# Kernel tuning notes

Hardware: AMD Instinct MI355X
Metric: run time of the kernel (lower is better)

The kernel has to match this reference:

```python
"""Hybrid decoder block (1 layer): macaron SwiGLU -> parallel [sliding-window GQA with sinks + T5 relative bias | HGRN2 gated linear recurrence] merged by per-channel sigmoid gates -> macaron SwiGLU -> gated per-layer input embedding -> final RMSNorm.

Inputs:  x (BATCH, SEQ, D_MODEL) float32, p (DEPTH, BATCH, SEQ, PLE_DIM) float32, plus parameters.
Output:  (BATCH, SEQ, D_MODEL).
All token mixing is causal (position t reads positions <= t).
"""
import jax, jax.numpy as jnp
from jax import lax
import numpy as np

D_MODEL = 1024
BATCH = 32
SEQ = 2048
DEPTH = 1

HEAD_DIM = 64
N_Q_HEADS = 8
N_KV_HEADS = 2
WINDOW = 128
ATT_BLOCK = 128
N_BUCKETS = 32
MAX_DISTANCE = 128
REC_HEADS = 4
REC_KEY_DIM = 128
REC_VAL_DIM = 128
REC_CHUNK = 64
D_FF = 2816
PLE_DIM = 256
EPS = 1e-6

ATT_Q_W = N_Q_HEADS * HEAD_DIM
ATT_KV_W = N_KV_HEADS * HEAD_DIM
REC_K_W = REC_HEADS * REC_KEY_DIM
REC_V_W = REC_HEADS * REC_VAL_DIM
IN_W = ATT_Q_W + 2 * ATT_KV_W + 2 * REC_K_W + 2 * REC_V_W + 2 * D_MODEL


def _split_points():
    widths = [ATT_Q_W, ATT_KV_W, ATT_KV_W, REC_K_W, REC_K_W, REC_V_W, REC_V_W, D_MODEL]
    return [int(v) for v in np.cumsum(widths)]


def rms_norm(x, g):
    xf = x.astype(jnp.float32)
    y = xf * lax.rsqrt(jnp.mean(xf * xf, axis=-1, keepdims=True) + EPS)
    return (y * g.astype(jnp.float32)).astype(x.dtype)


def swiglu(x, w_in, w_out):
    gate, up = jnp.split(x @ w_in, 2, axis=-1)
    return (jax.nn.silu(gate) * up) @ w_out


def t5_band_buckets():
    """Static causal T5 buckets and distances for the banded layout: query qi of block n
    against keys kj of blocks [n-1, n]; distance = (ATT_BLOCK + qi) - kj. Shapes [blk, 2*blk]."""
    qi = np.arange(ATT_BLOCK)[:, None] + ATT_BLOCK
    kj = np.arange(2 * ATT_BLOCK)[None, :]
    dist = qi - kj
    n = np.maximum(dist, 0)
    max_exact = N_BUCKETS // 2
    large = max_exact + (np.log(np.maximum(n, 1) / max_exact)
                         / np.log(MAX_DISTANCE / max_exact)
                         * (N_BUCKETS - max_exact)).astype(np.int32)
    large = np.minimum(large, N_BUCKETS - 1)
    bucket = np.where(n < max_exact, n, large).astype(np.int32)
    return bucket, dist.astype(np.int32)


def sliding_window_attention(q, k, v, rel_table, sinks):
    """q [B,S,Hq,dh], k/v [B,S,Hkv,dh], rel_table [N_BUCKETS,Hq], sinks [Hq] -> [B,S,Hq*dh]."""
    B, S = q.shape[0], q.shape[1]
    nb = S // ATT_BLOCK
    G = N_Q_HEADS // N_KV_HEADS
    qb = q.reshape(B, nb, ATT_BLOCK, N_KV_HEADS, G, HEAD_DIM)

    def band(t):
        t = t.reshape(B, nb, ATT_BLOCK, N_KV_HEADS, HEAD_DIM)
        prev = jnp.pad(t, ((0, 0), (1, 0), (0, 0), (0, 0), (0, 0)))[:, :-1]
        return jnp.concatenate([prev, t], axis=2)

    kb, vb = band(k), band(v)
    s = jnp.einsum('bnqhgd,bnkhd->bnhgqk', qb, kb).astype(jnp.float32) * (HEAD_DIM ** -0.5)
    bucket, dist = t5_band_buckets()
    bias = rel_table.astype(jnp.float32)[bucket]
    bias = bias.transpose(2, 0, 1).reshape(N_KV_HEADS, G, ATT_BLOCK, 2 * ATT_BLOCK)
    key_pos = (jnp.arange(nb)[:, None, None] * ATT_BLOCK - ATT_BLOCK
               + jnp.arange(2 * ATT_BLOCK)[None, None, :])
    dist_j = jnp.asarray(dist)[None]
    valid = (dist_j >= 0) & (dist_j < WINDOW) & (key_pos >= 0)
    s = jnp.where(valid[None, :, None, None], s + bias, -jnp.inf)
    sink = sinks.astype(jnp.float32).reshape(N_KV_HEADS, G, 1, 1)
    m = jnp.maximum(jnp.max(s, axis=-1, keepdims=True), sink)
    e = jnp.exp(s - m)
    probs = e / (jnp.sum(e, axis=-1, keepdims=True) + jnp.exp(sink - m))
    o = jnp.einsum('bnhgqk,bnkhd->bnqhgd', probs.astype(v.dtype), vb)
    return o.reshape(B, S, ATT_Q_W)


def hgrn2_recurrence(q, f_logit, i, lb):
    """HGRN2: f = lb + (1-lb)*sigmoid(f_logit); S_t = diag(f_t) S_{t-1} + (1-f_t) i_t^T; o_t = S_t^T q_t.
    q, f_logit [B,S,H,dk], i [B,S,H,dv], lb [H*dk]. Chunkwise over REC_CHUNK positions."""
    B, S = q.shape[0], q.shape[1]
    nc = S // REC_CHUNK
    lbf = lb.astype(jnp.float32).reshape(REC_HEADS, REC_KEY_DIM)
    f = lbf + (1.0 - lbf) * jax.nn.sigmoid(f_logit.astype(jnp.float32))
    log_f = jnp.log(f)
    k = 1.0 - f

    def to_chunks(t):
        return t.reshape(B, nc, REC_CHUNK, REC_HEADS, t.shape[-1]).transpose(1, 0, 3, 2, 4)

    qc = to_chunks(q.astype(jnp.float32))
    kc = to_chunks(k)
    vc = to_chunks(i.astype(jnp.float32))
    gc = to_chunks(log_f)
    causal = jnp.tril(jnp.ones((REC_CHUNK, REC_CHUNK), dtype=bool))[:, :, None]

    def step(state, inp):
        qt, kt, vt, gt = inp
        b = jnp.cumsum(gt, axis=2)
        diff = b[:, :, :, None, :] - b[:, :, None, :, :]
        decay = jnp.exp(jnp.where(causal, diff, -jnp.inf))
        attn = jnp.einsum('bhtd,bhsd,bhtsd->bhts', qt, kt, decay)
        o = (jnp.einsum('bhts,bhsv->bhtv', attn, vt)
             + jnp.einsum('bhtd,bhdv->bhtv', qt * jnp.exp(b), state))
        b_last = b[:, :, -1:, :]
        new_state = (jnp.exp(b_last[:, :, 0, :])[..., None] * state
                     + jnp.einsum('bhsd,bhsv->bhdv', kt * jnp.exp(b_last - b), vt))
        return new_state, o

    s0 = jnp.zeros((B, REC_HEADS, REC_KEY_DIM, REC_VAL_DIM), jnp.float32)
    _, o = lax.scan(step, s0, (qc, kc, vc, gc))
    return o.transpose(1, 0, 3, 2, 4).reshape(B, S, REC_HEADS, REC_VAL_DIM).astype(q.dtype)


def setup_inputs(seed: int = 0) -> dict:
    key = jax.random.key(seed)
    ks = jax.random.split(key, 24)
    f32 = jnp.float32

    def nrm(k, shape, scale):
        return jax.random.normal(k, shape, f32) * scale

    def gain(k, shape):
        return 1.0 + 0.05 * jax.random.normal(k, shape, f32)

    return {
        "x": nrm(ks[0], (BATCH, SEQ, D_MODEL), 1.0),
        "p": nrm(ks[1], (DEPTH, BATCH, SEQ, PLE_DIM), 1.0),
        "rel_bias": nrm(ks[2], (N_BUCKETS, N_Q_HEADS), 0.5),
        "lb_param": nrm(ks[3], (DEPTH + 1, REC_K_W), 1.0),
        "norm_ffn1": gain(ks[4], (DEPTH, D_MODEL)),
        "w_ffn1_in": nrm(ks[5], (DEPTH, D_MODEL, 2 * D_FF), D_MODEL ** -0.5),
        "w_ffn1_out": nrm(ks[6], (DEPTH, D_FF, D_MODEL), D_FF ** -0.5),
        "norm_mix": gain(ks[7], (DEPTH, D_MODEL)),
        "w_in": nrm(ks[8], (DEPTH, D_MODEL, IN_W), D_MODEL ** -0.5),
        "attn_sinks": nrm(ks[9], (DEPTH, N_Q_HEADS), 1.0),
        "rec_norm": gain(ks[10], (DEPTH, REC_VAL_DIM)),
        "w_att_proj": nrm(ks[11], (DEPTH, ATT_Q_W, D_MODEL), ATT_Q_W ** -0.5),
        "w_rec_proj": nrm(ks[12], (DEPTH, REC_V_W, D_MODEL), REC_V_W ** -0.5),
        "w_out": nrm(ks[13], (DEPTH, D_MODEL, D_MODEL), D_MODEL ** -0.5),
        "norm_ffn2": gain(ks[14], (DEPTH, D_MODEL)),
        "w_ffn2_in": nrm(ks[15], (DEPTH, D_MODEL, 2 * D_FF), D_MODEL ** -0.5),
        "w_ffn2_out": nrm(ks[16], (DEPTH, D_FF, D_MODEL), D_FF ** -0.5),
        "norm_ple": gain(ks[17], (DEPTH, D_MODEL)),
        "w_ple_gate": nrm(ks[18], (DEPTH, D_MODEL, D_MODEL), D_MODEL ** -0.5),
        "w_ple_proj": nrm(ks[19], (DEPTH, PLE_DIM, D_MODEL), PLE_DIM ** -0.5),
        "norm_final": gain(ks[20], (D_MODEL,)),
    }


def reference(x, p, rel_bias, lb_param, norm_ffn1, w_ffn1_in, w_ffn1_out, norm_mix, w_in,
              attn_sinks, rec_norm, w_att_proj, w_rec_proj, w_out, norm_ffn2, w_ffn2_in,
              w_ffn2_out, norm_ple, w_ple_gate, w_ple_proj, norm_final):
    B, S = x.shape[0], x.shape[1]
    lower_bounds = jnp.cumsum(jax.nn.softmax(lb_param.astype(jnp.float32), axis=0), axis=0)
    splits = _split_points()
    h = x
    for layer in range(DEPTH):
        h = h + 0.5 * swiglu(rms_norm(h, norm_ffn1[layer]), w_ffn1_in[layer], w_ffn1_out[layer])

        u = rms_norm(h, norm_mix[layer])
        proj = u @ w_in[layer]
        aq, ak, av, rq, rf, ri, rg, ga, gb = jnp.split(proj, splits, axis=-1)

        att = sliding_window_attention(
            aq.reshape(B, S, N_Q_HEADS, HEAD_DIM),
            ak.reshape(B, S, N_KV_HEADS, HEAD_DIM),
            av.reshape(B, S, N_KV_HEADS, HEAD_DIM),
            rel_bias, attn_sinks[layer])

        rec = hgrn2_recurrence(
            rq.reshape(B, S, REC_HEADS, REC_KEY_DIM),
            rf.reshape(B, S, REC_HEADS, REC_KEY_DIM),
            ri.reshape(B, S, REC_HEADS, REC_VAL_DIM),
            lower_bounds[layer])
        rec = rms_norm(rec, rec_norm[layer]).reshape(B, S, REC_V_W) * jax.nn.sigmoid(rg)

        y_a = att @ w_att_proj[layer]
        y_b = rec @ w_rec_proj[layer]
        merged = jax.nn.sigmoid(ga) * y_a + jax.nn.sigmoid(gb) * y_b
        h = h + merged @ w_out[layer]

        h = h + 0.5 * swiglu(rms_norm(h, norm_ffn2[layer]), w_ffn2_in[layer], w_ffn2_out[layer])

        gate = jax.nn.sigmoid(rms_norm(h, norm_ple[layer]) @ w_ple_gate[layer])
        h = h + gate * (p[layer] @ w_ple_proj[layer])
    return rms_norm(h, norm_final)
```

## Files before the change

kernel.hip:

```cpp
#include <hip/hip_runtime.h>
#include <hip/hip_cooperative_groups.h>
#include <cstdio>
#include <cstdint>
namespace cg = cooperative_groups;
namespace pg8 {
#define PG8_LAS __attribute__((address_space(3)))
typedef unsigned short bf16_t;
typedef short bf16x8 __attribute__((ext_vector_type(8)));
typedef float f32x4 __attribute__((ext_vector_type(4)));
typedef unsigned u32x4 __attribute__((ext_vector_type(4)));
constexpr int BM = 256, BK = 64, HALF = 128, HTB = HALF * BK * 2  , STAGE_BYTES = 8 * HTB, NXCD = 8, WGM = 8;

__host__ __device__ __forceinline__ int lds_byte(int r, int c) { const int st = (r >> 4) * 2 + (c >> 5), rr = r & 15, cc = c & 31, ob = rr * 64 + cc * 2; return st * 1024 + (ob ^ (((ob >> 9) & 1) << 5)); }
__host__ __device__ __forceinline__ void stage_rc(int b, int& R, int& C) { const int st = b / 1024, sb = b % 1024, swz = sb ^ (((sb >> 9) & 1) << 5); R = (st >> 1) * 16 + swz / 64; C = (st & 1) * 32 + (swz % 64) / 2; }
__host__ __device__ __forceinline__ int perm32(int rho) { const int n = rho >> 4, i = rho & 15; return 8 * (i >> 2) + 4 * n + (i & 3); }

struct Unit { int pm, pn; };
struct Gemm { const bf16_t* A; const bf16_t* Bt; int M, N, K; };

struct StaticOrder {
    int nM, nN, nwg, G, c;
    __host__ __device__ void init(int M, int N, int G_, int c_) { nM = M / BM; nN = N / BM; nwg = nM * nN; G = G_; c = c_; }
    __host__ __device__ bool next(int i, Unit& u) const {
        const long L = (long)i * G + c; if (L >= nwg) return false;
// ... 32 lines not shown
                unsigned ww[4];
#pragma unroll
                for (int n = 0; n < 2; ++n) {
                    const f32x4 ag = acc[ai][0][m][n], au = acc[ai][1][m][n];
                    const f32x4 t = ag * nrl;
                    f32x4 e; e[0] = __builtin_amdgcn_exp2f(t[0]); e[1] = __builtin_amdgcn_exp2f(t[1]); e[2] = __builtin_amdgcn_exp2f(t[2]); e[3] = __builtin_amdgcn_exp2f(t[3]);
                    const f32x4 d = e + 1.0f;
                    f32x4 r; r[0] = __builtin_amdgcn_rcpf(d[0]); r[1] = __builtin_amdgcn_rcpf(d[1]); r[2] = __builtin_amdgcn_rcpf(d[2]); r[3] = __builtin_amdgcn_rcpf(d[3]);
                    const f32x4 a = (ag * au) * (r * rsq2);
                    ww[2 * n] = cvt_pk_bf16(a[0], a[1]); ww[2 * n + 1] = cvt_pk_bf16(a[2], a[3]);
                }
                u32x4 w; w.x = ww[0]; w.y = ww[1]; w.z = ww[2]; w.w = ww[3];
                *(u32x4*)(O + (size_t)row * 2816 + col0) = w;
            }
    }
};

#define UNPK8(V_, lo4, hi4) do { const u32x4 v__ = (V_); lo4 = (f32x4){bflo(v__.x), bfhi(v__.x), bflo(v__.y), bfhi(v__.y)}; hi4 = (f32x4){bflo(v__.z), bfhi(v__.z), bflo(v__.w), bfhi(v__.w)}; } while (0)
#define SUMSQ8(a, b) (((a)[0] * (a)[0] + (a)[1] * (a)[1]) + ((a)[2] * (a)[2] + (a)[3] * (a)[3]) + ((b)[0] * (b)[0] + (b)[1] * (b)[1]) + ((b)[2] * (b)[2] + (b)[3] * (b)[3]))
template <bool BASE_F32> struct EpiRes {
    static constexpr bool PERM = true, AFTER_DRAIN = false, ROWSTAT = false;
    const float* base; bf16_t* hb; float* ssout; float alpha;
    __device__ __forceinline__ void operator()(const f32x4 (&acc)[2][2][4][2], const Unit& u, int wr, int wc, int fr, int fq, const PG8_LAS float* rs, PG8_LAS float* xch, int tid) const {
        const int row0 = u.pm * BM + wr * 64 + fr, col0 = u.pn * BM + wc * 32 + 8 * fq;
        if constexpr (!BASE_F32) {
            u32x4 pw[2][4][2];
#pragma unroll
            for (int ai = 0; ai < 2; ++ai)
#pragma unroll
                for (int m = 0; m < 4; ++m)
#pragma unroll
                    for (int bj = 0; bj < 2; ++bj) pw[ai][m][bj] = *(const u32x4*)(hb + (size_t)(row0 + ai * HALF + m * 16) * 1024 + col0 + bj * HALF);
#pragma unroll
            for (int ai = 0; ai < 2; ++ai)
#pragma unroll
                for (int m = 0; m < 4; ++m) {
                    const int row = row0 + ai * HALF + m * 16; float s = 0.f;
#pragma unroll
                    for (int bj = 0; bj < 2; ++bj) {
                        const size_t off = (size_t)row * 1024 + col0 + bj * HALF;
                        f32x4 b0, b1; UNPK8(pw[ai][m][bj], b0, b1);
                        const f32x4 o0 = b0 + acc[ai][bj][m][0] * alpha, o1 = b1 + acc[ai][bj][m][1] * alpha;
                        u32x4 w; w.x = cvt_pk_bf16(o0[0], o0[1]); w.y = cvt_pk_bf16(o0[2], o0[3]); w.z = cvt_pk_bf16(o1[0], o1[1]); w.w = cvt_pk_bf16(o1[2], o1[3]);
                        *(u32x4*)(hb + off) = w;
                        s += SUMSQ8(o0, o1);
                    }
                    s += __shfl_xor(s, 16); s += __shfl_xor(s, 32);
                    if (fq == 0) xch[(row - u.pm * BM) * 4 + wc] = s;
                }
        } else {
            f32x4 pb[2][2][2][2];
#define ER_LOAD(slot, g) do { _Pragma("unroll") for (int mm = 0; mm < 2; ++mm) _Pragma("unroll") for (int bj = 0; bj < 2; ++bj) { \
                const size_t off_ = (size_t)(row0 + ((g) >> 1) * HALF + (2 * ((g) & 1) + mm) * 16) * 1024 + col0 + bj * HALF; \
                pb[slot][mm][bj][0] = *(const f32x4*)(base + off_); pb[slot][mm][bj][1] = *(const f32x4*)(base + off_ + 4); } } while (0)
            ER_LOAD(0, 0);
#pragma unroll
            for (int g = 0; g < 4; ++g) {
                if (g + 1 < 4) ER_LOAD((g + 1) & 1, g + 1);
#pragma unroll
                for (int mm = 0; mm < 2; ++mm) {
                    const int ai = g >> 1, m = 2 * (g & 1) + mm; const int row = row0 + ai * HALF + m * 16; float s = 0.f;
#pragma unroll
                    for (int bj = 0; bj < 2; ++bj) {
                        const size_t off = (size_t)row * 1024 + col0 + bj * HALF;
                        const f32x4 o0 = pb[g & 1][mm][bj][0] + acc[ai][bj][m][0] * alpha, o1 = pb[g & 1][mm][bj][1] + acc[ai][bj][m][1] * alpha;
                        u32x4 w; w.x = cvt_pk_bf16(o0[0], o0[1]); w.y = cvt_pk_bf16(o0[2], o0[3]); w.z = cvt_pk_bf16(o1[0], o1[1]); w.w = cvt_pk_bf16(o1[2], o1[3]);
                        *(u32x4*)(hb + off) = w;
                        s += SUMSQ8(o0, o1);
                    }
                    s += __shfl_xor(s, 16); s += __shfl_xor(s, 32);
                    if (fq == 0) xch[(row - u.pm * BM) * 4 + wc] = s;
                }
            }
#undef ER_LOAD
        }
        asm volatile("s_waitcnt lgkmcnt(0)\n\ts_barrier" ::: "memory");
        if (tid < BM) { const f32x4 q4 = *(const PG8_LAS f32x4*)(xch + tid * 4); ssout[((size_t)u.pm * BM + tid) * 4 + u.pn] = (q4[0] + q4[1]) + (q4[2] + q4[3]); }
    }
};

struct EpiWin {
    static constexpr bool PERM = true, AFTER_DRAIN = false, ROWSTAT = true;
    const float* ss; const float* lbp; bf16_t *Q, *Kb, *VT, *RQ, *RG, *RIT, *SG, *GA, *GB;
    __device__ __forceinline__ void operator()(const f32x4 (&acc)[2][2][4][2], const Unit& u, int wr, int wc, int fr, int fq, const PG8_LAS float* rs, PG8_LAS float* xch, int tid) const {
        const int pn = u.pn, row0 = u.pm * BM + wr * 64 + fr, cl = wc * 32 + 8 * fq;
        int kind = 0; float scale = 1.f; bf16_t* dst = Q; int pitch = 512, cbase = 0; int trw = 0;
        if (pn < 2) { dst = Q; cbase = pn * 256; scale = 0.125f; }
        else if (pn == 2) { dst = Kb; pitch = 128; cbase = 0; }
        else if (pn < 5) { dst = RQ; cbase = (pn - 3) * 256; }
        else if (pn < 7) { dst = RG; cbase = (pn - 5) * 256; kind = 1; }
        else if (pn < 9) { dst = RIT; cbase = (pn - 7) * 256; trw = 512; }
        else if (pn < 11) { dst = SG; cbase = (pn - 9) * 256; kind = 2; }
        else if (pn < 15) { dst = GA; pitch = 1024; cbase = (pn - 11) * 256; kind = 2; }
        else { dst = GB; pitch = 1024; cbase = (pn - 15) * 256; kind = 2; }
        f32x4 lb[2][2];
#pragma unroll
        for (int bj = 0; bj < 2; ++bj)
#pragma unroll
            for (int n = 0; n < 2; ++n) lb[bj][n] = (f32x4){0.f, 0.f, 0.f, 0.f};
        if (kind == 1) {
#pragma unroll
            for (int bj = 0; bj < 2; ++bj)
#pragma unroll
                for (int n = 0; n < 2; ++n) {
                    const int c = cbase + bj * HALF + cl + 4 * n;
                    const f32x4 p0 = *(const f32x4*)(lbp + c), p1 = *(const f32x4*)(lbp + 512 + c);
#pragma unroll
                    for (int j = 0; j < 4; ++j) lb[bj][n][j] = sigm(p0[j] - p1[j]);
                }
        }
        float rv[2][4];
#pragma unroll
        for (int ai = 0; ai < 2; ++ai)
#pragma unroll
            for (int m = 0; m < 4; ++m) { const f32x4 q4 = *(const PG8_LAS f32x4*)(rs + (ai * HALF + wr * 64 + m * 16 + fr) * 4); rv[ai][m] = (q4[0] + q4[1]) + (q4[2] + q4[3]); }
        PG8_LAS unsigned short* tsw = (PG8_LAS unsigned short*)xch + (wr * 4 + wc) * 1280;
#pragma unroll
        for (int ai = 0; ai < 2; ++ai)
#pragma unroll
            for (int mp = 0; mp < 2; ++mp)
#pragma unroll
                for (int bj = 0; bj < 2; ++bj) {
                    const bool tr = (trw != 0) || (pn == 2 && bj == 1);
#pragma unroll
                    for (int m2 = 0; m2 < 2; ++m2) {
                        const int m = 2 * mp + m2; const int row = row0 + ai * HALF + m * 16;
                        const float rinv = __builtin_amdgcn_rsqf(rv[ai][m] * (1.0f / 1024.0f) + RMS_EPS);
                        f32x4 v[2];
#pragma unroll
                        for (int n = 0; n < 2; ++n) {
                            v[n] = acc[ai][bj][m][n] * rinv;
                            if (kind == 0) v[n] = v[n] * scale;
                            else {
#pragma unroll
                                for (int j = 0; j < 4; ++j) v[n][j] = sigm(v[n][j]);
                                if (kind == 1) {
#pragma unroll
                                    for (int j = 0; j < 4; ++j) v[n][j] = __builtin_amdgcn_logf(lb[bj][n][j] + (1.0f - lb[bj][n][j]) * v[n][j]) * 0.69314718056f;
                                }
                            }
                        }
                        if (!tr) {
                            u32x4 w; w.x = cvt_pk_bf16(v[0][0], v[0][1]); w.y = cvt_pk_bf16(v[0][2], v[0][3]); w.z = cvt_pk_bf16(v[1][0], v[1][1]); w.w = cvt_pk_bf16(v[1][2], v[1][3]);
                            *(u32x4*)(dst + (size_t)row * pitch + cbase + bj * HALF + cl) = w;
                        } else {
#pragma unroll
                            for (int n = 0; n < 2; ++n)
#pragma unroll
                                for (int j = 0; j < 4; ++j) tsw[(8 * fq + 4 * n + j) * 40 + m2 * 16 + fr] = (unsigned short)(cvt_pk_bf16(v[n][j], v[n][j]) & 0xffffu);
                        }
                    }
                    if (tr) {
                        const int lane = fq * 16 + fr, col = lane >> 1, half = lane & 1;
                        const u32x4 t0 = *(const PG8_LAS u32x4*)(tsw + col * 40 + half * 16), t1 = *(const PG8_LAS u32x4*)(tsw + col * 40 + half * 16 + 8);
                        bf16_t* tb = (pn == 2) ? VT : RIT; const int cw = (pn == 2) ? 128 : 512; const int c0 = ((pn == 2) ? 0 : cbase + bj * HALF) + wc * 32 + col;
                        const int rowg = u.pm * BM + ai * HALF + wr * 64 + mp * 32 + half * 16;
                        bf16_t* p = tb + (((size_t)((rowg >> 11) * cw + c0)) << 11) + (rowg & 2047);
                        *(u32x4*)p = t0; *(u32x4*)(p + 8) = t1;
                    }
                }
    }
};

template <bool ADD> struct EpiGate {
    static constexpr bool PERM = true, AFTER_DRAIN = false, ROWSTAT = false;
    const bf16_t* gate; bf16_t* MG;
    __device__ __forceinline__ void operator()(const f32x4 (&acc)[2][2][4][2], const Unit& u, int wr, int wc, int fr, int fq, const PG8_LAS float* rs, PG8_LAS float* xch, int tid) const {
        const int row0 = u.pm * BM + wr * 64 + fr, col0 = u.pn * BM + wc * 32 + 8 * fq;
        u32x4 gwb[2][2][2], pwb[2][2][2];
#define EG_LOAD(slot, g) do { _Pragma("unroll") for (int mm = 0; mm < 2; ++mm) _Pragma("unroll") for (int bj = 0; bj < 2; ++bj) { \
            const size_t off_ = (size_t)(row0 + ((g) >> 1) * HALF + (2 * ((g) & 1) + mm) * 16) * 1024 + col0 + bj * HALF; \
            gwb[slot][mm][bj] = *(const u32x4*)(gate + off_); if (ADD) pwb[slot][mm][bj] = *(const u32x4*)(MG + off_); } } while (0)
        EG_LOAD(0, 0);
#pragma unroll
        for (int g = 0; g < 4; ++g) {
            if (g + 1 < 4) EG_LOAD((g + 1) & 1, g + 1);
#pragma unroll
            for (int mm = 0; mm < 2; ++mm) {
                const int ai = g >> 1, m = 2 * (g & 1) + mm; const int row = row0 + ai * HALF + m * 16;
#pragma unroll
                for (int bj = 0; bj < 2; ++bj) {
                    const size_t off = (size_t)row * 1024 + col0 + bj * HALF;
                    f32x4 g0, g1; UNPK8(gwb[g & 1][mm][bj], g0, g1);
                    f32x4 o0 = g0 * acc[ai][bj][m][0], o1 = g1 * acc[ai][bj][m][1];
                    if (ADD) { f32x4 p0, p1; UNPK8(pwb[g & 1][mm][bj], p0, p1); o0 += p0; o1 += p1; }
                    u32x4 w; w.x = cvt_pk_bf16(o0[0], o0[1]); w.y = cvt_pk_bf16(o0[2], o0[3]); w.z = cvt_pk_bf16(o1[0], o1[1]); w.w = cvt_pk_bf16(o1[2], o1[3]);
                    *(u32x4*)(MG + off) = w;
                }
            }
        }
#undef EG_LOAD
    }
};

struct EpiStoreBf16 {
    static constexpr bool PERM = true, AFTER_DRAIN = false, ROWSTAT = false;
    bf16_t* T;
    __device__ __forceinline__ void operator()(const f32x4 (&acc)[2][2][4][2], const Unit& u, int wr, int wc, int fr, int fq, const PG8_LAS float* rs, PG8_LAS float* xch, int tid) const {
        const int row0 = u.pm * BM + wr * 64 + fr, col0 = u.pn * BM + wc * 32 + 8 * fq;
#pragma unroll
        for (int ai = 0; ai < 2; ++ai)
#pragma unroll
            for (int m = 0; m < 4; ++m) {
                const int row = row0 + ai * HALF + m * 16;
#pragma unroll
                for (int bj = 0; bj < 2; ++bj) {
                    const size_t off = (size_t)row * 1024 + col0 + bj * HALF;
                    const f32x4 a0 = acc[ai][bj][m][0], a1 = acc[ai][bj][m][1];
                    u32x4 w; w.x = cvt_pk_bf16(a0[0], a0[1]); w.y = cvt_pk_bf16(a0[2], a0[3]); w.z = cvt_pk_bf16(a1[0], a1[1]); w.w = cvt_pk_bf16(a1[2], a1[3]);
                    *(u32x4*)(T + off) = w;
                }
            }
    }
// ... 120 lines not shown
            PG8_LDB(B0, 0, 0); PG8_SCHED; PG8_LDA(At, 0, 0); PG8_STAGE(PG8_SA(1, 1), a1 + hstep, voffA);
            PG8_WAIT_L(8); PG8_BAR; PG8_WAIT_L(0); PG8_MMA(0, 0, At, B0); PG8_BAR; PG8_SCHED;
            PG8_LDB(B1, 0, 1); PG8_STAGE(PG8_SB(0, 0), b2, voffB);
            PG8_BAR; PG8_WAIT_L(0); PG8_MMA(0, 1, At, B1); PG8_BAR;
            PG8_LDA(At, 0, 1); PG8_STAGE(PG8_SA(0, 0), a2, voffA);
            PG8_BAR; PG8_WAIT_L(0); PG8_MMA(1, 0, At, B0); PG8_BAR; PG8_SCHED;
            PG8_STAGE(PG8_SB(0, 1), b2 + hstep, voffB);
            PG8_WAIT_V(6); PG8_BAR; PG8_MMA(1, 1, At, B1); PG8_BAR;
            PG8_LDB(B0, 1, 0); PG8_SCHED; PG8_LDA(At, 1, 0); PG8_STAGE(PG8_SA(0, 1), a2 + hstep, voffA);
            PG8_WAIT_L(8); PG8_BAR; PG8_WAIT_L(0); PG8_MMA(0, 0, At, B0); PG8_BAR; PG8_SCHED;
            PG8_LDB(B1, 1, 1); PG8_STAGE(PG8_SB(1, 0), b3, voffB);
            PG8_BAR; PG8_WAIT_L(0); PG8_MMA(0, 1, At, B1); PG8_BAR;
            PG8_LDA(At, 1, 1); PG8_STAGE(PG8_SA(1, 0), a3, voffA);
            PG8_BAR; PG8_WAIT_L(0); PG8_MMA(1, 0, At, B0); PG8_BAR; PG8_SCHED;
            PG8_STAGE(PG8_SB(1, 1), b3 + hstep, voffB);
            PG8_WAIT_V(6); PG8_BAR; PG8_MMA(1, 1, At, B1); PG8_BAR;
            }
        }
        if constexpr (ALIGN_EPI) { if (wr == 0) PG8_BAR; }
        if constexpr (!Epi::AFTER_DRAIN) { int t2_ = threadIdx.x; asm volatile("" : "+v"(t2_)); const int l2_ = t2_ & 63, w2_ = __builtin_amdgcn_readfirstlane(t2_ >> 6);
            E(acc, cur, w2_ >> 2, w2_ & 3, l2_ & 15, l2_ >> 4, (const PG8_LAS float*)(lds + 133120 + (ui & 1) * 4096), (PG8_LAS float*)(lds + 141312), t2_); S.done(cur); }
        if (!has_next) break;
#pragma unroll
        for (int a = 0; a < 2; ++a)
#pragma unroll
            for (int b = 0; b < 2; ++b)
#pragma unroll
                for (int m = 0; m < 4; ++m)
#pragma unroll
                    for (int n = 0; n < 2; ++n) acc[a][b][m][n] = (f32x4){0.f, 0.f, 0.f, 0.f};
        cur = nxt; cA = nA; cB = nB; ++ui;
        if constexpr (ALIGN_EPI) { if (wr == 1) PG8_BAR; }
        PG8_ROWSTAT_DMA(cur, ui);
    }
    PG8_WAIT_V(0);
    if constexpr (!ALIGN_EPI) { if (wr == 0) PG8_BAR; }
    PG8_BAR;
    if constexpr (Epi::AFTER_DRAIN) { E.fused(acc, cur, wr, wc, fr, fq, lds, wid, lane); S.done(cur); }
#undef PG8_SA
#undef PG8_SB
#undef PG8_STAGE
#undef PG8_LDA
#undef PG8_LDB
#undef PG8_MMA
#undef PG8_WAIT_V
#undef PG8_WAIT_L
#undef PG8_BAR
#undef PG8_SCHED
#undef PG8_ROWSTAT_DMA
}
}

constexpr int MTOK = 65536, DM = 1024, DFF = 2816, SEQL = 2048, NBATCH = 32, INW = 4864, PLE = 256;
constexpr int LDS_BYTES = 163840;
#define LAS __attribute__((address_space(3)))
typedef unsigned short bf16_t;
typedef float f32x4 __attribute__((ext_vector_type(4)));
typedef unsigned u32x4 __attribute__((ext_vector_type(4)));
typedef unsigned u32x2 __attribute__((ext_vector_type(2)));

constexpr size_t MiB = 1u << 20;
constexpr size_t WS_SS = 948 * MiB;
constexpr size_t WS_BAR = 1536 * 1024;
constexpr int MISC_OFF = 132096;
constexpr size_t WS_W1IN = 2 * MiB;
constexpr size_t WS_W1OUT = WS_W1IN + (size_t)5632 * 1024 * 2;
constexpr size_t WS_WIN = WS_W1OUT + (size_t)1024 * 2816 * 2;
constexpr size_t WS_WATT = WS_WIN + (size_t)4864 * 1024 * 2;
constexpr size_t WS_WREC = WS_WATT + (size_t)1024 * 512 * 2;
constexpr size_t WS_WOUT = WS_WREC + (size_t)1024 * 512 * 2;
constexpr size_t WS_W2IN = WS_WOUT + (size_t)1024 * 1024 * 2;
constexpr size_t WS_W2OUT = WS_W2IN + (size_t)5632 * 1024 * 2;
constexpr size_t WS_WG = WS_W2OUT + (size_t)1024 * 2816 * 2;
constexpr size_t WS_WP = WS_WG + (size_t)1024 * 1024 * 2;
constexpr size_t WS_WEND = WS_WP + (size_t)1024 * 256 * 2;
static_assert(WS_WEND <= 52 * MiB, "weights");
constexpr size_t WS_HB = 52 * MiB;
constexpr size_t WS_PB = WS_HB + 128 * MiB;
constexpr size_t WS_ATT = WS_PB + 32 * MiB;
constexpr size_t WS_REC = WS_ATT + 64 * MiB;
constexpr size_t WS_A = WS_REC + 64 * MiB;
constexpr size_t WS_Q = WS_A;
constexpr size_t WS_K = WS_Q + 64 * MiB;
constexpr size_t WS_VT = WS_K + 16 * MiB;
constexpr size_t WS_RQ = WS_VT + 16 * MiB;
constexpr size_t WS_RG = WS_RQ + 64 * MiB;
constexpr size_t WS_RIT = WS_RG + 64 * MiB;
constexpr size_t WS_SG = WS_RIT + 64 * MiB;
constexpr size_t WS_GA = WS_SG + 64 * MiB;
constexpr size_t WS_GB = WS_GA + 128 * MiB;
constexpr size_t WS_END = WS_GB + 128 * MiB;
constexpr size_t WS_ACT = WS_A;
constexpr size_t WS_MG = WS_A;
constexpr size_t WS_T = WS_A;
static_assert(WS_END <= 948 * MiB && WS_SS + (size_t)5 * MTOK * 16 <= 1024 * MiB, "d_ws map");

__device__ __forceinline__ float bf2f(unsigned short b) { return __uint_as_float((unsigned)b << 16); }
__device__ __forceinline__ float bflo(unsigned w) { return __uint_as_float(w << 16); }
__device__ __forceinline__ float bfhi(unsigned w) { return __uint_as_float(w & 0xffff0000u); }
__device__ __forceinline__ unsigned pk2(float lo, float hi) { return pg8::cvt_pk_bf16(lo, hi); }
#define LDS_WAIT() asm volatile("s_waitcnt lgkmcnt(0)" ::: "memory")

__constant__ unsigned char T5_BUCKET[128] = {0, 1, 2, 3, 4, 5, 6, 7, 8, 9, 10, 11, 12, 13, 14, 15, 16, 16, 16, 17, 17, 18, 18, 18, 19, 19, 19, 20, 20, 20, 20, 21, 21, 21, 21, 22, 22, 22, 22, 22, 23, 23, 23, 23, 23, 23, 24, 24, 24, 24, 24, 24, 25, 25, 25, 25, 25, 25, 25, 26, 26, 26, 26, 26, 26, 26, 26, 27, 27, 27, 27, 27, 27, 27, 27, 27, 27, 28, 28, 28, 28, 28, 28, 28, 28, 28, 28, 29, 29, 29, 29, 29, 29, 29, 29, 29, 29, 29, 29, 30, 30, 30, 30, 30, 30, 30, 30, 30, 30, 30, 30, 30, 30, 31, 31, 31, 31, 31, 31, 31, 31, 31, 31, 31, 31, 31, 31, 31};

__device__ __forceinline__ void p0_transpose_item(const float* W, int K, int N, bf16_t* WT, const float* gain, int swz, LAS float* scr, int item, int lane) {
    const int nblk = N / 32, kb = item / nblk, nb = item % nblk, k0 = 64 * kb, n0 = 32 * nb;
    int drow0 = n0;
    if (swz) { const int up = n0 >= DFF ? 1 : 0; const int j = n0 - up * DFF; drow0 = 256 * (j >> 7) + (j & 127) + 128 * up; }
#pragma unroll
    for (int i = 0; i < 32; ++i) { const int kk = 2 * i + (lane >> 5); const float g = gain ? gain[k0 + kk] : 1.0f; scr[kk * 33 + (lane & 31)] = W[(size_t)(k0 + kk) * N + n0 + (lane & 31)] * g; }
    LDS_WAIT(); asm volatile("" ::: "memory");
    const int c = lane & 7;
#pragma unroll
    for (int j = 0; j < 4; ++j) { const int n = (lane >> 3) + 8 * j; const LAS float* s = scr + (8 * c) * 33 + n;
        u32x4 o; o.x = pk2(s[0 * 33], s[1 * 33]); o.y = pk2(s[2 * 33], s[3 * 33]); o.z = pk2(s[4 * 33], s[5 * 33]); o.w = pk2(s[6 * 33], s[7 * 33]);
        *(u32x4*)(WT + (size_t)(drow0 + n) * K + k0 + 8 * c) = o; }
    LDS_WAIT(); asm volatile("" ::: "memory");
}

struct Args { const float* in[21]; float* out; unsigned char* ws; };

__device__ __forceinline__ void p0_prologue(const Args& a, LAS unsigned char* lds, int tid, int lane, int wave, int G) {
    unsigned char* ws = a.ws;
    LAS float* scr = (LAS float*)(lds + wave * 16384);
    const int gw = blockIdx.x * 8 + wave, NGW = G * 8;
    constexpr int I1 = 16 * 176, I2 = 44 * 32, I3 = 16 * 152, I4 = 8 * 32, I6 = 16 * 32, I10 = 4 * 32;
    constexpr int NITEMS = I1 + I2 + I3 + I4 + I4 + I6 + I1 + I2 + I6 + I10;
    float* ss = (float*)(ws + WS_SS);
    bf16_t* HB = (bf16_t*)(ws + WS_HB);
    for (int pass = 0; pass < 2; ++pass) {
    if ((pass ^ (wave & 1)) == 0) {
    for (int it = gw; it < NITEMS; it += NGW) {
        int r = it;
        if (r < I1) { p0_transpose_item(a.in[5], 1024, 5632, (bf16_t*)(ws + WS_W1IN), a.in[4], 1, scr, r, lane); continue; } r -= I1;
        if (r < I2) { p0_transpose_item(a.in[6], 2816, 1024, (bf16_t*)(ws + WS_W1OUT), nullptr, 0, scr, r, lane); continue; } r -= I2;
        if (r < I3) { p0_transpose_item(a.in[8], 1024, 4864, (bf16_t*)(ws + WS_WIN), a.in[7], 0, scr, r, lane); continue; } r -= I3;
        if (r < I4) { p0_transpose_item(a.in[11], 512, 1024, (bf16_t*)(ws + WS_WATT), nullptr, 0, scr, r, lane); continue; } r -= I4;
        if (r < I4) { p0_transpose_item(a.in[12], 512, 1024, (bf16_t*)(ws + WS_WREC), nullptr, 0, scr, r, lane); continue; } r -= I4;
        if (r < I6) { p0_transpose_item(a.in[13], 1024, 1024, (bf16_t*)(ws + WS_WOUT), nullptr, 0, scr, r, lane); continue; } r -= I6;
        if (r < I1) { p0_transpose_item(a.in[15], 1024, 5632, (bf16_t*)(ws + WS_W2IN), a.in[14], 1, scr, r, lane); continue; } r -= I1;
        if (r < I2) { p0_transpose_item(a.in[16], 2816, 1024, (bf16_t*)(ws + WS_W2OUT), nullptr, 0, scr, r, lane); continue; } r -= I2;
        if (r < I6) { p0_transpose_item(a.in[18], 1024, 1024, (bf16_t*)(ws + WS_WG), a.in[17], 0, scr, r, lane); continue; } r -= I6;
        p0_transpose_item(a.in[19], 256, 1024, (bf16_t*)(ws + WS_WP), nullptr, 0, scr, r, lane);
    }
    } else {
    for (int m = gw; m < MTOK; m += 4 * NGW) {
        f32x4 v[4][4]; float s[4];
#pragma unroll
        for (int q = 0; q < 4; ++q) { const int mq = (m + q * NGW < MTOK) ? m + q * NGW : m; const f32x4* xr = (const f32x4*)(a.in[0] + (size_t)mq * DM) + lane;
#pragma unroll
            for (int j = 0; j < 4; ++j) v[q][j] = xr[64 * j]; }
#pragma unroll
        for (int q = 0; q < 4; ++q) { s[q] = 0.f;
#pragma unroll
            for (int j = 0; j < 4; ++j) s[q] += (v[q][j].x * v[q][j].x + v[q][j].y * v[q][j].y) + (v[q][j].z * v[q][j].z + v[q][j].w * v[q][j].w); }
#pragma unroll
        for (int o = 1; o < 64; o <<= 1) {
#pragma unroll
            for (int q = 0; q < 4; ++q) s[q] += __shfl_xor(s[q], o); }
#pragma unroll
        for (int q = 0; q < 4; ++q) { const int mq = m + q * NGW;
            if (mq < MTOK) { u32x2* o8 = (u32x2*)(HB + (size_t)mq * DM) + lane;
#pragma unroll
                for (int j = 0; j < 4; ++j) { u32x2 w; w.x = pk2(v[q][j].x, v[q][j].y); w.y = pk2(v[q][j].z, v[q][j].w); o8[64 * j] = w; }
                if (lane == 0) *(f32x4*)(ss + (size_t)mq * 4) = (f32x4){s[q], 0.f, 0.f, 0.f}; } }
    }
    }
    }
    const int gt = blockIdx.x * 512 + tid, NGT = G * 512;
    bf16_t* PB = (bf16_t*)(ws + WS_PB);
    for (int i = gt; i < MTOK * PLE / 8; i += 4 * NGT) {
        f32x4 p0[4], p1[4];
#pragma unroll
        for (int q = 0; q < 4; ++q) { const int iq = (i + q * NGT < MTOK * PLE / 8) ? i + q * NGT : i; p0[q] = ((const f32x4*)a.in[1])[2 * iq]; p1[q] = ((const f32x4*)a.in[1])[2 * iq + 1]; }
#pragma unroll
        for (int q = 0; q < 4; ++q) { const int iq = i + q * NGT;
            if (iq < MTOK * PLE / 8) { u32x4 w; w.x = pk2(p0[q].x, p0[q].y); w.y = pk2(p0[q].z, p0[q].w); w.z = pk2(p1[q].x, p1[q].y); w.w = pk2(p1[q].z, p1[q].w); ((u32x4*)PB)[iq] = w; } }
    }
}


struct PartOrder {
    pg8::StaticOrder S; int pm0;
    __device__ void init(int Mpart, int N, int G, int c, int pm0_) { S.init(Mpart, N, G, c); pm0 = pm0_; }
    __device__ bool next(int i, pg8::Unit& u) const { const bool r = S.next(i, u); u.pm += pm0; return r; }
    __device__ __forceinline__ void a_ready(const pg8::Unit&) const {}
    __device__ __forceinline__ void done(const pg8::Unit&) const {}
};

struct RevOrder {
    pg8::StaticOrder S; int nr;
    __device__ void init(int M, int N, int G, int c) { S.init(M, N, G, c); nr = (S.nwg + G - 1) / G; }
    __device__ bool next(int i, pg8::Unit& u) const { if (i >= nr) return false; return S.next(nr - 1 - i, u); }
    __device__ __forceinline__ void a_ready(const pg8::Unit&) const {}
    __device__ __forceinline__ void done(const pg8::Unit&) const {}
};
#define XB_TMO      128
#define XB_XCNT(j)  (256  + 64 * (j))
#define XB_XSUB(j)  (1280 + 64 * (j))
#define XB_XGEN(j)  (2304 + 64 * (j))
#define XB_TOP      3328
#define XB_TOPGEN   3392
#define XCD_BAR_WORDS 3456
#define XB_SPIN_CAP (1u << 18)

__device__ __forceinline__ unsigned xb_ld(unsigned* p)              { return __hip_atomic_load(p, __ATOMIC_RELAXED, __HIP_MEMORY_SCOPE_AGENT); }
__device__ __forceinline__ unsigned xb_add(unsigned* p, unsigned v) { return __hip_atomic_fetch_add(p, v, __ATOMIC_RELAXED, __HIP_MEMORY_SCOPE_AGENT); }
__device__ __forceinline__ unsigned xb_xcc_id() { return (unsigned)__builtin_amdgcn_s_getreg((3 << 11) | 20) & 0xFu; }
#define XB_SPIN(cond, bar) do { unsigned _sp = 0; while (cond) { __builtin_amdgcn_s_sleep(1); \
    if ((++_sp & 255u) == 0u) { if (xb_ld(&(bar)[XB_TMO])) break; if (_sp > XB_SPIN_CAP) { atomicAdd(&(bar)[XB_TMO], 1u); break; } } } } while (0)

struct XcdBarrier {
    unsigned* bar; unsigned x;
    volatile LAS unsigned* st;
};

__device__ __forceinline__ XcdBarrier xcd_barrier_post(unsigned* bar, volatile LAS unsigned* st) {
    XcdBarrier b; b.bar = bar; b.x = xb_xcc_id(); b.st = st;
    if (threadIdx.x == 0) (void)xb_add(&bar[XB_XCNT(b.x)], 1u);
    return b;
}
__device__ __forceinline__ void xcd_barrier_complete(unsigned* bar, unsigned x, unsigned& nloc, unsigned& nx) {
    const unsigned G = gridDim.x * gridDim.y * gridDim.z;
    unsigned sum, cnt, mine, sp = 0u;
    for (;;) {
        sum = 0u; cnt = 0u; mine = 0u;
#pragma unroll
        for (unsigned j = 0; j < 16; ++j) { const unsigned c = xb_ld(&bar[XB_XCNT(j)]); sum += c; cnt += (c > 0u) ? 1u : 0u; mine = (j == x) ? c : mine; }
        if (sum == G) break;
        __builtin_amdgcn_s_sleep(1);
        if ((++sp & 255u) == 0u) { if (xb_ld(&bar[XB_TMO])) break; if (sp > XB_SPIN_CAP) { atomicAdd(&bar[XB_TMO], 1u); break; } }
    }
    nloc = mine > 0u ? mine : 1u; nx = cnt > 0u ? cnt : 1u;
}

__device__ __forceinline__ void xcd_barrier(const XcdBarrier& b) {
    asm volatile("s_waitcnt vmcnt(0)" ::: "memory");
    __syncthreads();
    if (threadIdx.x == 0) {
        unsigned* bar = b.bar;
        __builtin_amdgcn_s_waitcnt(0);
        unsigned nloc = b.st[0], nx = b.st[1];
        if (nloc == 0u) { xcd_barrier_complete(bar, b.x, nloc, nx); b.st[0] = nloc; b.st[1] = nx; }
        const unsigned old = xb_add(&bar[XB_XSUB(b.x)], 1u);
        const unsigned gen = old / nloc;
        if (old + 1u == (gen + 1u) * nloc) {
            __builtin_amdgcn_fence(__ATOMIC_RELEASE, "agent");
            asm volatile("s_waitcnt vmcnt(0)" ::: "memory");
            const unsigned og = xb_add(&bar[XB_TOP], 1u);
            const unsigned tg = og / nx;
            if (og + 1u == (tg + 1u) * nx) xb_add(&bar[XB_TOPGEN], 1u);
            else XB_SPIN(xb_ld(&bar[XB_TOPGEN]) == tg, bar);
            __builtin_amdgcn_fence(__ATOMIC_ACQUIRE, "agent");
            xb_add(&bar[XB_XGEN(b.x)], 1u);
            asm volatile("s_waitcnt vmcnt(0)" ::: "memory");
        } else {
            XB_SPIN(xb_ld(&bar[XB_XGEN(b.x)]) == gen, bar);
            __builtin_amdgcn_fence(__ATOMIC_ACQUIRE, "agent");
            asm volatile("s_waitcnt vmcnt(0)" ::: "memory");
        }
    }
    __syncthreads();
}
typedef short bf16x8 __attribute__((ext_vector_type(8)));
typedef float f32x16 __attribute__((ext_vector_type(16)));
typedef float f32x2_t __attribute__((ext_vector_type(2)));
typedef __bf16 bf16x2_t __attribute__((ext_vector_type(2)));
__device__ __forceinline__ unsigned cvtpk_s(float lo, float hi) { f32x2_t v = {lo, hi}; bf16x2_t b = __builtin_convertvector(v, bf16x2_t); return __builtin_bit_cast(unsigned, b); }
__device__ __forceinline__ float ex(float x) { return __builtin_amdgcn_exp2f(x * 1.44269504f); }
#define LBAR() asm volatile("s_waitcnt lgkmcnt(0)\n\ts_barrier" ::: "memory")
#define MFMA32(a, b, c) __builtin_amdgcn_mfma_f32_32x32x16_bf16((a), (b), (c), 0, 0, 0)
__device__ __forceinline__ int crow(int r, int hi) { return (r & 3) + 8 * (r >> 2) + 4 * hi; }
__device__ __forceinline__ bf16x8 pack8(const f32x16& x, int s) {
    u32x4 p; p.x = cvtpk_s(x[8 * s], x[8 * s + 1]); p.y = cvtpk_s(x[8 * s + 2], x[8 * s + 3]); p.z = cvtpk_s(x[8 * s + 4], x[8 * s + 5]); p.w = cvtpk_s(x[8 * s + 6], x[8 * s + 7]);
    return __builtin_bit_cast(bf16x8, p);
}
__device__ __forceinline__ bf16x8 ld2x8(const LAS unsigned char* p) {
    const u32x2 lo = *(const LAS u32x2*)p, hi = *(const LAS u32x2*)(p + 16);
    u32x4 v; v.x = lo.x; v.y = lo.y; v.z = hi.x; v.w = hi.y; return __builtin_bit_cast(bf16x8, v);
}

__device__ __forceinline__ void attn_mfma_units(LAS unsigned char* lds, int u0, int ustride, int nunits, const bf16_t* Q, const bf16_t* Kb, const bf16_t* VT, const float* relb, const float* sinks, bf16_t* ATT, int tid) {
    constexpr int KP = 144, VP = 520;
    constexpr float LOG2E = 1.44269504f;
    LAS unsigned char* Ks = lds; LAS unsigned char* Vs = lds + 256 * KP; LAS float* ext = (LAS float*)(lds + 256 * KP + 64 * VP);
    const int lane = tid & 63, wv = tid >> 6, g = wv >> 1, l32 = lane & 31, hi = lane >> 5;
    const int skey = tid >> 1, shalf = tid & 1, sd = tid >> 3, sseg = tid & 7;
    u32x4 kw[4], vw[4];
#define AT_LOAD(u_) do { const int b_ = (u_) >> 5, n_ = ((u_) >> 1) & 15, hk_ = (u_) & 1; \
        const int kpos_ = n_ * 128 - 128 + skey, vpos_ = n_ * 128 - 128 + sseg * 32; \
        const u32x4* ks_ = (const u32x4*)(Kb + (size_t)(b_ * SEQL + (kpos_ < 0 ? 0 : kpos_)) * 128 + hk_ * 64 + shalf * 32); \
        const u32x4* vs_ = (const u32x4*)(VT + ((size_t)((b_ * 2 + hk_) * 64 + sd) << 11) + (vpos_ < 0 ? 0 : vpos_)); \
        _Pragma("unroll") for (int i = 0; i < 4; ++i) { kw[i] = ks_[i]; vw[i] = vs_[i]; } \
        if (kpos_ < 0) { _Pragma("unroll") for (int i = 0; i < 4; ++i) kw[i] = (u32x4){0u, 0u, 0u, 0u}; } \
        if (vpos_ < 0) { _Pragma("unroll") for (int i = 0; i < 4; ++i) vw[i] = (u32x4){0u, 0u, 0u, 0u}; } } while (0)
    if (u0 < nunits) AT_LOAD(u0);
    for (int unit = u0; unit < nunits; unit += ustride) {
        const int b = unit >> 5, n = (unit >> 1) & 15, hk = unit & 1, head = hk * 4 + g;
        {   LAS u32x4* d = (LAS u32x4*)(Ks + skey * KP + shalf * 64);
#pragma unroll
            for (int i = 0; i < 4; ++i) d[i] = kw[i];
            LAS u32x2* dd = (LAS u32x2*)(Vs + sd * VP + sseg * 64);
#pragma unroll
            for (int i = 0; i < 4; ++i) { u32x2 a; a.x = vw[i].x; a.y = vw[i].y; u32x2 c; c.x = vw[i].z; c.y = vw[i].w; dd[2 * i] = a; dd[2 * i + 1] = c; }
            for (int i = tid; i < 4 * 192; i += 512) { const int gg = i / 192, dist = i % 192 - 32;
                ext[i] = (dist >= 0 && dist < 128) ? relb[(int)T5_BUCKET[dist & 127] * 8 + hk * 4 + gg] * LOG2E : -INFINITY; }
        }
        bf16x8 qc[2][4];
#pragma unroll
        for (int sb = 0; sb < 2; ++sb) { const size_t row_ = (size_t)b * SEQL + n * 128 + 32 * (2 * (wv & 1) + sb) + l32;
#pragma unroll
            for (int ds = 0; ds < 4; ++ds) qc[sb][ds] = *(const bf16x8*)(Q + row_ * 512 + head * 64 + 16 * ds + 8 * hi); }
        LBAR();
// ... 265 lines not shown
    grid.sync();

    { Gemm g{HB, (const bf16_t*)(ws + WS_W1IN), MTOK, 2 * DFF, DM}; StaticOrder S; S.init(MTOK, 2 * DFF, G, bx); pg8::EpiSwiglu E{ACT, ss0};
      gemm_phase<pg8::EpiSwiglu, StaticOrder, true, true>(lds, g, S, E); }
    xcd_barrier(xbar);
    { Gemm g{ACT, (const bf16_t*)(ws + WS_W1OUT), MTOK, DM, DFF}; StaticOrder S; S.init(MTOK, DM, G, bx); pg8::EpiRes<true> E{a.in[0], HB, ss1, 0.5f};
      gemm_phase<pg8::EpiRes<true>, StaticOrder, true, true>(lds, g, S, E); }
    xcd_barrier(xbar);
    { Gemm g{HB, (const bf16_t*)(ws + WS_WIN), MTOK, INW, DM}; StaticOrder S; S.init(MTOK, INW, G, bx); pg8::EpiWin E{ss1, a.in[3], Qb, Kb, VT, RQ, RG, RIT, SG, GA, GB};
      gemm_phase<pg8::EpiWin, StaticOrder, true, true>(lds, g, S, E); }
    xcd_barrier(xbar);
    {
        const int nrec = (G >= 256) ? 128 : G / 2;
        if (bx < nrec) { FRESH_TID(); for (int u = bx; u < NBATCH * 4; u += nrec) REC_UNIT(lds, u, RQ, RG, RIT, SG, a.in[10], REC, tid); }
        if (bx >= nrec) {
            const int na = G - nrec;
            { FRESH_TID();
            attn_mfma_units(lds, bx - nrec, na, NBATCH * 16 * 2, Qb, Kb, VT, a.in[2], a.in[9], ATT, tid); }
            Gemm g{PB, (const bf16_t*)(ws + WS_WP), MTOK, DM, PLE}; StaticOrder S; S.init(MTOK, DM, na, bx - nrec); pg8::EpiStoreBf16 E{TPB};
            gemm_phase<pg8::EpiStoreBf16, StaticOrder, true, true>(lds, g, S, E);
        }
    }
    xcd_barrier(xbar);
    { Gemm g{ATT, (const bf16_t*)(ws + WS_WATT), MTOK, DM, 512}; StaticOrder S; S.init(MTOK, DM, G, bx); pg8::EpiGate<false> E{GA, MG};
      gemm_phase<pg8::EpiGate<false>, StaticOrder, true, true>(lds, g, S, E); }
    { Gemm g{REC, (const bf16_t*)(ws + WS_WREC), MTOK, DM, 512}; StaticOrder S; S.init(MTOK, DM, G, bx); pg8::EpiGate<true> E{GB, MG};
      gemm_phase<pg8::EpiGate<true>, StaticOrder, true, true>(lds, g, S, E); }
    xcd_barrier(xbar);
    { Gemm g{MG, (const bf16_t*)(ws + WS_WOUT), MTOK, DM, DM}; StaticOrder S; S.init(MTOK, DM, G, bx); pg8::EpiRes<false> E{nullptr, HB, ss2, 1.0f};
      gemm_phase<pg8::EpiRes<false>, StaticOrder, true, true>(lds, g, S, E); }
    xcd_barrier(xbar);
    { Gemm g{HB, (const bf16_t*)(ws + WS_W2IN), MTOK, 2 * DFF, DM}; StaticOrder S; S.init(MTOK, 2 * DFF, G, bx); pg8::EpiSwiglu E{ACT, ss2};
      gemm_phase<pg8::EpiSwiglu, StaticOrder, true, true>(lds, g, S, E); }
    xcd_barrier(xbar);
    { Gemm g{ACT, (const bf16_t*)(ws + WS_W2OUT), MTOK, DM, DFF}; StaticOrder S; S.init(MTOK, DM, G, bx); pg8::EpiRes<false> E{nullptr, HB, ss3, 0.5f};
      gemm_phase<pg8::EpiRes<false>, StaticOrder, true, true>(lds, g, S, E); }
    xcd_barrier(xbar);
    { Gemm g{HB, (const bf16_t*)(ws + WS_WG), MTOK, DM, DM}; StaticOrder S; S.init(MTOK, DM, G, bx); pg8::EpiPle2 E{ss3, TPB, HB, H4B, ss4};
      gemm_phase<pg8::EpiPle2, StaticOrder, true, true>(lds, g, S, E); }
    xcd_barrier(xbar);
    {
        FRESH_TID();
        const int gw = bx * 8 + wave, NGW = G * 8;
        const f32x4* gf = (const f32x4*)a.in[20] + lane;
        f32x4 gv[4];
#pragma unroll
        for (int j = 0; j < 4; ++j) gv[j] = gf[64 * j];
        for (int m = gw; m < MTOK; m += 4 * NGW) {
            u32x2 w[4][4]; float rin[4];
#pragma unroll
            for (int q = 0; q < 4; ++q) { const int mq = (m + q * NGW < MTOK) ? m + q * NGW : m; const u32x2* hr = (const u32x2*)(H4B + (size_t)mq * DM) + lane;
                { const f32x4 q4 = *(const f32x4*)(ss4 + (size_t)mq * 4); rin[q] = (q4[0] + q4[1]) + (q4[2] + q4[3]); }
#pragma unroll
                for (int j = 0; j < 4; ++j) w[q][j] = hr[64 * j]; }
#pragma unroll
            for (int q = 0; q < 4; ++q) { const int mq = m + q * NGW;
                if (mq < MTOK) { const float rinv = __builtin_amdgcn_rsqf(rin[q] * (1.0f / 1024.0f) + 1e-6f); f32x4* xr = (f32x4*)(out + (size_t)mq * DM) + lane;
#pragma unroll
                    for (int j = 0; j < 4; ++j) { f32x4 v = (f32x4){bflo(w[q][j].x), bfhi(w[q][j].x), bflo(w[q][j].y), bfhi(w[q][j].y)}; v = v * rinv * gv[j]; xr[64 * j] = v; } } }
        }
    }
}

extern "C" void kernel_launch(void* const* d_in, const int* in_sizes, int n_in, void* d_out, int out_size, void* d_ws, size_t ws_size, hipStream_t stream) {
    static int grid = 0;
    if (grid == 0) {
        int dev = 0, cus = 0, per_cu = 0;
        (void)hipGetDevice(&dev);
        (void)hipDeviceGetAttribute(&cus, hipDeviceAttributeMultiprocessorCount, dev);
        (void)hipFuncSetAttribute((const void*)fwd_megakernel, hipFuncAttributeMaxDynamicSharedMemorySize, LDS_BYTES);
        if (hipOccupancyMaxActiveBlocksPerMultiprocessor(&per_cu, (const void*)fwd_megakernel, 512, LDS_BYTES) != hipSuccess || per_cu < 1) per_cu = 1;
        (void)hipGetLastError();
        if (cus <= 0) cus = 256;
        grid = cus * per_cu;
    }
    (void)hipMemsetAsync((unsigned char*)d_ws + WS_BAR, 0, XCD_BAR_WORDS * 4, stream);
    Args a{};
    for (int i = 0; i < 21; ++i) a.in[i] = (const float*)d_in[i];
    a.out = (float*)d_out; a.ws = (unsigned char*)d_ws;
    void* args[] = {&a};
    hipError_t e = hipLaunchCooperativeKernel((const void*)fwd_megakernel, dim3(grid), dim3(512), args, LDS_BYTES, stream);
    if (e != hipSuccess) fprintf(stderr, "cooperative launch failed: %s (grid %d)\n", hipGetErrorString(e), grid);
}
```

Baseline: 3.610 ms.

## Use nontemporal loads/stores for streaming data and simplify transposed epilogue writes

```diff
diff --git a/kernel.hip b/kernel.hip
--- a/kernel.hip
+++ b/kernel.hip
@@ -108,7 +108,7 @@
             f32x4 pb[2][2][2][2];
 #define ER_LOAD(slot, g) do { _Pragma("unroll") for (int mm = 0; mm < 2; ++mm) _Pragma("unroll") for (int bj = 0; bj < 2; ++bj) { \
                 const size_t off_ = (size_t)(row0 + ((g) >> 1) * HALF + (2 * ((g) & 1) + mm) * 16) * 1024 + col0 + bj * HALF; \
-                pb[slot][mm][bj][0] = *(const f32x4*)(base + off_); pb[slot][mm][bj][1] = *(const f32x4*)(base + off_ + 4); } } while (0)
+                pb[slot][mm][bj][0] = __builtin_nontemporal_load((const f32x4*)(base + off_)); pb[slot][mm][bj][1] = __builtin_nontemporal_load((const f32x4*)(base + off_ + 4)); } } while (0)
             ER_LOAD(0, 0);
 #pragma unroll
             for (int g = 0; g < 4; ++g) {
@@ -170,51 +170,42 @@
         for (int ai = 0; ai < 2; ++ai)
 #pragma unroll
             for (int m = 0; m < 4; ++m) { const f32x4 q4 = *(const PG8_LAS f32x4*)(rs + (ai * HALF + wr * 64 + m * 16 + fr) * 4); rv[ai][m] = (q4[0] + q4[1]) + (q4[2] + q4[3]); }
-        PG8_LAS unsigned short* tsw = (PG8_LAS unsigned short*)xch + (wr * 4 + wc) * 1280;
 #pragma unroll
         for (int ai = 0; ai < 2; ++ai)
 #pragma unroll
-            for (int mp = 0; mp < 2; ++mp)
+            for (int m = 0; m < 4; ++m) {
+                const int row = row0 + ai * HALF + m * 16;
+                const float rinv = __builtin_amdgcn_rsqf(rv[ai][m] * (1.0f / 1024.0f) + RMS_EPS);
 #pragma unroll
                 for (int bj = 0; bj < 2; ++bj) {
-                    const bool tr = (trw != 0) || (pn == 2 && bj == 1);
-#pragma unroll
-                    for (int m2 = 0; m2 < 2; ++m2) {
-                        const int m = 2 * mp + m2; const int row = row0 + ai * HALF + m * 16;
-                        const float rinv = __builtin_amdgcn_rsqf(rv[ai][m] * (1.0f / 1024.0f) + RMS_EPS);
-                        f32x4 v[2];
-#pragma unroll
-                        for (int n = 0; n < 2; ++n) {
-                            v[n] = acc[ai][bj][m][n] * rinv;
-                            if (kind == 0) v[n] = v[n] * scale;
-                            else {
-#pragma unroll
-                                for (int j = 0; j < 4; ++j) v[n][j] = sigm(v[n][j]);
-                                if (kind == 1) {
-#pragma unroll
-                                    for (int j = 0; j < 4; ++j) v[n][j] = __builtin_amdgcn_logf(lb[bj][n][j] + (1.0f - lb[bj][n][j]) * v[n][j]) * 0.69314718056f;
-                                }
+                    f32x4 v[2];
+#pragma unroll
+                    for (int n = 0; n < 2; ++n) {
+                        v[n] = acc[ai][bj][m][n] * rinv;
+                        if (kind == 0) v[n] = v[n] * scale;
+                        else {
+#pragma unroll
+                            for (int j = 0; j < 4; ++j) v[n][j] = sigm(v[n][j]);
+                            if (kind == 1) {
+#pragma unroll
+                                for (int j = 0; j < 4; ++j) v[n][j] = __builtin_amdgcn_logf(lb[bj][n][j] + (1.0f - lb[bj][n][j]) * v[n][j]) * 0.69314718056f;
                             }
                         }
-                        if (!tr) {
-                            u32x4 w; w.x = cvt_pk_bf16(v[0][0], v[0][1]); w.y = cvt_pk_bf16(v[0][2], v[0][3]); w.z = cvt_pk_bf16(v[1][0], v[1][1]); w.w = cvt_pk_bf16(v[1][2], v[1][3]);
-                            *(u32x4*)(dst + (size_t)row * pitch + cbase + bj * HALF + cl) = w;
-                        } else {
-#pragma unroll
-                            for (int n = 0; n < 2; ++n)
-#pragma unroll
-                                for (int j = 0; j < 4; ++j) tsw[(8 * fq + 4 * n + j) * 40 + m2 * 16 + fr] = (unsigned short)(cvt_pk_bf16(v[n][j], v[n][j]) & 0xffffu);
-                        }
                     }
-                    if (tr) {
-                        const int lane = fq * 16 + fr, col = lane >> 1, half = lane & 1;
-                        const u32x4 t0 = *(const PG8_LAS u32x4*)(tsw + col * 40 + half * 16), t1 = *(const PG8_LAS u32x4*)(tsw + col * 40 + half * 16 + 8);
-                        bf16_t* tb = (pn == 2) ? VT : RIT; const int cw = (pn == 2) ? 128 : 512; const int c0 = ((pn == 2) ? 0 : cbase + bj * HALF) + wc * 32 + col;
-                        const int rowg = u.pm * BM + ai * HALF + wr * 64 + mp * 32 + half * 16;
-                        bf16_t* p = tb + (((size_t)((rowg >> 11) * cw + c0)) << 11) + (rowg & 2047);
-                        *(u32x4*)p = t0; *(u32x4*)(p + 8) = t1;
+                    const bool tr = (trw != 0) || (pn == 2 && bj == 1);
+                    if (!tr) {
+                        u32x4 w; w.x = cvt_pk_bf16(v[0][0], v[0][1]); w.y = cvt_pk_bf16(v[0][2], v[0][3]); w.z = cvt_pk_bf16(v[1][0], v[1][1]); w.w = cvt_pk_bf16(v[1][2], v[1][3]);
+                        *(u32x4*)(dst + (size_t)row * pitch + cbase + bj * HALF + cl) = w;
+                    } else {
+                        bf16_t* tb = (pn == 2) ? VT : RIT; const int cw = (pn == 2) ? 128 : 512; const int c0 = (pn == 2) ? cl : cbase + bj * HALF + cl;
+                        bf16_t* p = tb + (((size_t)((row >> 11) * cw + c0)) << 11) + (row & 2047);
+#pragma unroll
+                        for (int n = 0; n < 2; ++n)
+#pragma unroll
+                            for (int j = 0; j < 4; ++j) p[(size_t)(4 * n + j) << 11] = (bf16_t)(cvt_pk_bf16(v[n][j], v[n][j]) & 0xffffu);
                     }
                 }
+            }
     }
 };
 
@@ -441,7 +432,8 @@
 }
 
 constexpr int MTOK = 65536, DM = 1024, DFF = 2816, SEQL = 2048, NBATCH = 32, INW = 4864, PLE = 256;
-constexpr int LDS_BYTES = 163840;
+constexpr int STAGGER_US = 2;
+constexpr int LDS_BYTES = 147456;
 #define LAS __attribute__((address_space(3)))
 typedef unsigned short bf16_t;
 typedef float f32x4 __attribute__((ext_vector_type(4)));
@@ -497,7 +489,7 @@
     int drow0 = n0;
     if (swz) { const int up = n0 >= DFF ? 1 : 0; const int j = n0 - up * DFF; drow0 = 256 * (j >> 7) + (j & 127) + 128 * up; }
 #pragma unroll
-    for (int i = 0; i < 32; ++i) { const int kk = 2 * i + (lane >> 5); const float g = gain ? gain[k0 + kk] : 1.0f; scr[kk * 33 + (lane & 31)] = W[(size_t)(k0 + kk) * N + n0 + (lane & 31)] * g; }
+    for (int i = 0; i < 32; ++i) { const int kk = 2 * i + (lane >> 5); const float g = gain ? gain[k0 + kk] : 1.0f; scr[kk * 33 + (lane & 31)] = __builtin_nontemporal_load(W + (size_t)(k0 + kk) * N + n0 + (lane & 31)) * g; }
     LDS_WAIT(); asm volatile("" ::: "memory");
     const int c = lane & 7;
 #pragma unroll
@@ -538,7 +530,7 @@
 #pragma unroll
         for (int q = 0; q < 4; ++q) { const int mq = (m + q * NGW < MTOK) ? m + q * NGW : m; const f32x4* xr = (const f32x4*)(a.in[0] + (size_t)mq * DM) + lane;
 #pragma unroll
-            for (int j = 0; j < 4; ++j) v[q][j] = xr[64 * j]; }
+            for (int j = 0; j < 4; ++j) v[q][j] = __builtin_nontemporal_load(xr + 64 * j); }
 #pragma unroll
         for (int q = 0; q < 4; ++q) { s[q] = 0.f;
 #pragma unroll
@@ -561,7 +553,7 @@
     for (int i = gt; i < MTOK * PLE / 8; i += 4 * NGT) {
         f32x4 p0[4], p1[4];
 #pragma unroll
-        for (int q = 0; q < 4; ++q) { const int iq = (i + q * NGT < MTOK * PLE / 8) ? i + q * NGT : i; p0[q] = ((const f32x4*)a.in[1])[2 * iq]; p1[q] = ((const f32x4*)a.in[1])[2 * iq + 1]; }
+        for (int q = 0; q < 4; ++q) { const int iq = (i + q * NGT < MTOK * PLE / 8) ? i + q * NGT : i; p0[q] = __builtin_nontemporal_load((const f32x4*)a.in[1] + 2 * iq); p1[q] = __builtin_nontemporal_load((const f32x4*)a.in[1] + 2 * iq + 1); }
 #pragma unroll
         for (int q = 0; q < 4; ++q) { const int iq = i + q * NGT;
             if (iq < MTOK * PLE / 8) { u32x4 w; w.x = pk2(p0[q].x, p0[q].y); w.y = pk2(p0[q].z, p0[q].w); w.z = pk2(p1[q].x, p1[q].y); w.w = pk2(p1[q].z, p1[q].w); ((u32x4*)PB)[iq] = w; } }
@@ -648,6 +640,24 @@
             __builtin_amdgcn_fence(__ATOMIC_ACQUIRE, "agent");
             asm volatile("s_waitcnt vmcnt(0)" ::: "memory");
         }
+    }
+    __syncthreads();
+}
+
+__device__ __forceinline__ void xcd_group_barrier(const XcdBarrier& b) {
+    asm volatile("s_waitcnt vmcnt(0)" ::: "memory");
+    __syncthreads();
+    if (threadIdx.x == 0) {
+        unsigned* bar = b.bar;
+        __builtin_amdgcn_s_waitcnt(0);
+        unsigned nloc = b.st[0], nx = b.st[1];
+        if (nloc == 0u) { xcd_barrier_complete(bar, b.x, nloc, nx); b.st[0] = nloc; b.st[1] = nx; }
+        const unsigned old = xb_add(&bar[XB_XSUB(b.x)], 1u);
+        const unsigned gen = old / nloc;
+        if (old + 1u == (gen + 1u) * nloc) xb_add(&bar[XB_XGEN(b.x)], 1u);
+        else XB_SPIN(xb_ld(&bar[XB_XGEN(b.x)]) == gen, bar);
+        __builtin_amdgcn_fence(__ATOMIC_ACQUIRE, "agent");
+        asm volatile("s_waitcnt vmcnt(0)" ::: "memory");
     }
     __syncthreads();
 }
@@ -1019,12 +1029,12 @@
             for (int q = 0; q < 4; ++q) { const int mq = (m + q * NGW < MTOK) ? m + q * NGW : m; const u32x2* hr = (const u32x2*)(H4B + (size_t)mq * DM) + lane;
                 { const f32x4 q4 = *(const f32x4*)(ss4 + (size_t)mq * 4); rin[q] = (q4[0] + q4[1]) + (q4[2] + q4[3]); }
 #pragma unroll
-                for (int j = 0; j < 4; ++j) w[q][j] = hr[64 * j]; }
+                for (int j = 0; j < 4; ++j) w[q][j] = __builtin_nontemporal_load(hr + 64 * j); }
 #pragma unroll
             for (int q = 0; q < 4; ++q) { const int mq = m + q * NGW;
                 if (mq < MTOK) { const float rinv = __builtin_amdgcn_rsqf(rin[q] * (1.0f / 1024.0f) + 1e-6f); f32x4* xr = (f32x4*)(out + (size_t)mq * DM) + lane;
 #pragma unroll
-                    for (int j = 0; j < 4; ++j) { f32x4 v = (f32x4){bflo(w[q][j].x), bfhi(w[q][j].x), bflo(w[q][j].y), bfhi(w[q][j].y)}; v = v * rinv * gv[j]; xr[64 * j] = v; } } }
+                    for (int j = 0; j < 4; ++j) { f32x4 v = (f32x4){bflo(w[q][j].x), bfhi(w[q][j].x), bflo(w[q][j].y), bfhi(w[q][j].y)}; v = v * rinv * gv[j]; __builtin_nontemporal_store(v, xr + 64 * j); } } }
         }
     }
 }
```

Result: no change. 3.576 ms (-0.9%).
